# Optimization experiments

Measured on AMD Instinct MI355X. Metric: run time of the kernel, lower is better.

Reference implementation:

```python
"""Two layers of a hybrid decoder trunk with parallel head groups (Hymba-style).

Each layer is one conditioned mixer sub-layer with sandwich RMSNorm:
  (shift, scale, gate) = silu(c) @ W_ada + b_ada                       c: (BATCH, D_MODEL)
  h = RMSNorm_pre(x) * (1 + scale) + shift                             x: (BATCH, SEQ, D_MODEL)
  [x_rnn | g_rnn | x_pool | g_pool] = h @ W_in                         single combined input projection
  y_rnn  = RG-LRU(causal depthwise conv4(x_rnn)) * silu(g_rnn)         8 heads x 128
  y_pool = LayerScale(blockdiag(trailing multi-scale mean(x_pool) - x_pool)) * silu(g_pool)
                                                                       4 groups x 256, windows 2/4/8/16
  y = concat(y_rnn, y_pool) @ W_out                                    single output projection
  x = x + gate * RMSNorm_post(y)
All mixing is causal. Output: (BATCH, SEQ, D_MODEL).
"""
import jax
import jax.numpy as jnp
from jax import lax

D_MODEL = 1024
BATCH = 8
SEQ = 4096
DEPTH = 2

D_RNN = D_MODEL
D_POOL = D_MODEL
D_MIX = D_RNN + D_POOL
N_RNN_HEADS = 8
RNN_HEAD_DIM = D_RNN // N_RNN_HEADS
CONV_WIDTH = 4
LRU_C = 8.0
POOL_WINDOWS = (2, 4, 8, 16)
N_POOL_GROUPS = len(POOL_WINDOWS)
POOL_GROUP_DIM = D_POOL // N_POOL_GROUPS
NORM_EPS = 1e-6


def rmsnorm(x, g):
    xf = x.astype(jnp.float32)
    y = xf * lax.rsqrt(jnp.mean(xf * xf, axis=-1, keepdims=True) + NORM_EPS)
    return (y * g.astype(jnp.float32)).astype(x.dtype)


def causal_depthwise_conv(x, w, b):
    y = lax.conv_general_dilated(
        x, w[:, None, :].astype(x.dtype), window_strides=(1,),
        padding=[(CONV_WIDTH - 1, 0)],
        dimension_numbers=("NWC", "WIO", "NWC"),
        feature_group_count=x.shape[-1])
    return y + b


def rg_lru(x, w_a, b_a, w_x, b_x, lam):
    B, S, _ = x.shape
    xh = x.reshape(B, S, N_RNN_HEADS, RNN_HEAD_DIM)
    r = jax.nn.sigmoid(jnp.einsum("bshi,hij->bshj", xh, w_a) + b_a).reshape(B, S, D_RNN)
    i = jax.nn.sigmoid(jnp.einsum("bshi,hij->bshj", xh, w_x) + b_x).reshape(B, S, D_RNN)
    log_a = -LRU_C * r.astype(jnp.float32) * jax.nn.softplus(-lam.astype(jnp.float32))
    a = jnp.exp(log_a)
    mult = jnp.sqrt(-jnp.expm1(2.0 * log_a))
    u = mult * (i * x).astype(jnp.float32)

    def step(h, inp):
        a_t, u_t = inp
        h = a_t * h + u_t
        return h, h

    h0 = jnp.zeros((B, D_RNN), jnp.float32)
    _, hs = lax.scan(step, h0, (jnp.swapaxes(a, 0, 1), jnp.swapaxes(u, 0, 1)))
    return jnp.swapaxes(hs, 0, 1).astype(x.dtype)


def multi_scale_pool(x, w, b, scale):
    B, S, _ = x.shape
    xg = x.reshape(B, S, N_POOL_GROUPS, POOL_GROUP_DIM).astype(jnp.float32)
    cs = jnp.cumsum(xg, axis=1)
    t = jnp.arange(S)
    means = []
    for g, win in enumerate(POOL_WINDOWS):
        csg = cs[:, :, g]
        lagged = jnp.pad(csg, ((0, 0), (win, 0), (0, 0)))[:, :S]
        count = jnp.minimum(t + 1, win).astype(jnp.float32)[None, :, None]
        means.append((csg - lagged) / count)
    pooled = (jnp.stack(means, axis=2) - xg).astype(x.dtype)
    y = jnp.einsum("bsgi,gij->bsgj", pooled, w) + b
    return y.reshape(B, S, D_POOL) * scale


def setup_inputs(seed: int = 0) -> dict:
    key = jax.random.key(seed)
    ks = jax.random.split(key, 24)
    f32 = jnp.float32
    nrm = lambda k, shape, s: jax.random.normal(k, shape, f32) * s
    L = DEPTH
    x = jax.random.normal(ks[0], (BATCH, SEQ, D_MODEL), f32)
    c = jax.random.normal(ks[1], (BATCH, D_MODEL), f32)
    ada_w = nrm(ks[2], (L, D_MODEL, 3 * D_MODEL), 0.5 * D_MODEL ** -0.5)
    ada_b = nrm(ks[3], (L, 3 * D_MODEL), 0.01)
    pre_norm_g = 1.0 + nrm(ks[4], (L, D_MODEL), 0.05)
    w_in = nrm(ks[5], (L, D_MODEL, 2 * D_MIX), D_MODEL ** -0.5)
    conv_w = nrm(ks[6], (L, CONV_WIDTH, D_RNN), CONV_WIDTH ** -0.5)
    conv_b = nrm(ks[7], (L, D_RNN), 0.01)
    gate_a_w = nrm(ks[8], (L, N_RNN_HEADS, RNN_HEAD_DIM, RNN_HEAD_DIM), RNN_HEAD_DIM ** -0.5)
    gate_a_b = nrm(ks[9], (L, N_RNN_HEADS, RNN_HEAD_DIM), 0.01)
    gate_x_w = nrm(ks[10], (L, N_RNN_HEADS, RNN_HEAD_DIM, RNN_HEAD_DIM), RNN_HEAD_DIM ** -0.5)
    gate_x_b = nrm(ks[11], (L, N_RNN_HEADS, RNN_HEAD_DIM), 0.01)
    a_c = jax.random.uniform(ks[12], (L, D_RNN), f32, 0.9, 0.999)
    a0 = a_c ** (1.0 / LRU_C)
    lru_lambda = jnp.log(a0) - jnp.log1p(-a0)
    pool_w = nrm(ks[13], (L, N_POOL_GROUPS, POOL_GROUP_DIM, POOL_GROUP_DIM), POOL_GROUP_DIM ** -0.5)
    pool_b = nrm(ks[14], (L, N_POOL_GROUPS, POOL_GROUP_DIM), 0.01)
    pool_scale = jax.random.uniform(ks[15], (L, D_POOL), f32, 0.5, 1.5)
    w_out = nrm(ks[16], (L, D_MIX, D_MODEL), D_MIX ** -0.5)
    post_norm_g = 1.0 + nrm(ks[17], (L, D_MODEL), 0.05)
    return {"x": x, "c": c, "ada_w": ada_w, "ada_b": ada_b, "pre_norm_g": pre_norm_g,
            "w_in": w_in, "conv_w": conv_w, "conv_b": conv_b,
            "gate_a_w": gate_a_w, "gate_a_b": gate_a_b, "gate_x_w": gate_x_w, "gate_x_b": gate_x_b,
            "lru_lambda": lru_lambda, "pool_w": pool_w, "pool_b": pool_b, "pool_scale": pool_scale,
            "w_out": w_out, "post_norm_g": post_norm_g}


def reference(x, c, ada_w, ada_b, pre_norm_g, w_in, conv_w, conv_b,
              gate_a_w, gate_a_b, gate_x_w, gate_x_b, lru_lambda,
              pool_w, pool_b, pool_scale, w_out, post_norm_g):
    c_act = jax.nn.silu(c)
    for l in range(DEPTH):
        mod = c_act @ ada_w[l] + ada_b[l]
        shift, scale, gate = jnp.split(mod, 3, axis=-1)
        h = rmsnorm(x, pre_norm_g[l]) * (1.0 + scale[:, None, :]) + shift[:, None, :]
        proj = h @ w_in[l]
        x_rnn, g_rnn, x_pool, g_pool = jnp.split(
            proj, [D_RNN, 2 * D_RNN, 2 * D_RNN + D_POOL], axis=-1)
        u = causal_depthwise_conv(x_rnn, conv_w[l], conv_b[l])
        y_rnn = rg_lru(u, gate_a_w[l], gate_a_b[l], gate_x_w[l], gate_x_b[l],
                       lru_lambda[l]) * jax.nn.silu(g_rnn)
        y_pool = multi_scale_pool(x_pool, pool_w[l], pool_b[l], pool_scale[l]) * jax.nn.silu(g_pool)
        y = jnp.concatenate([y_rnn, y_pool], axis=-1) @ w_out[l]
        x = x + gate[:, None, :] * rmsnorm(y, post_norm_g[l])
    return x
```

## Files before the change

### kernel.hip

```cpp
#include <hip/hip_runtime.h>
#include <hip/hip_cooperative_groups.h>
#include <cstdio>
#include <cstdint>
namespace cg = cooperative_groups;
__device__ __forceinline__ int opaque_tid() { int t = threadIdx.x; asm volatile("" : "+v"(t)); return t; }
#if defined(__HIP_DEVICE_COMPILE__)
#pragma clang attribute push (__attribute__((target("no-packed-fp32-ops"))), apply_to = function)
#endif
__device__ __forceinline__ float u2f(unsigned x) { return __builtin_bit_cast(float, x); }
__device__ __forceinline__ float i2f(int x) { return __builtin_bit_cast(float, x); }
__device__ __forceinline__ int f2i(float x) { return __builtin_bit_cast(int, x); }
__device__ __forceinline__ int lane_id_() { return (int)__builtin_amdgcn_mbcnt_hi(~0u, __builtin_amdgcn_mbcnt_lo(~0u, 0u)); }
__device__ __forceinline__ float shfl_xor_(float v, int o) { return i2f(__builtin_amdgcn_ds_bpermute((lane_id_() ^ o) << 2, f2i(v))); }
__device__ __forceinline__ float row_last_(float v) { return i2f(__builtin_amdgcn_ds_bpermute((lane_id_() | 15) << 2, f2i(v))); }
__device__ __forceinline__ void sync_threads_() { __builtin_amdgcn_fence(__ATOMIC_RELEASE, "workgroup"); __builtin_amdgcn_s_barrier(); __builtin_amdgcn_fence(__ATOMIC_ACQUIRE, "workgroup"); }
namespace pg8 {
#define PG8_LAS __attribute__((address_space(3)))
typedef unsigned short bf16_t;
typedef short bf16x8 __attribute__((ext_vector_type(8)));
typedef float f32x4 __attribute__((ext_vector_type(4)));
typedef unsigned u32x4 __attribute__((ext_vector_type(4)));
constexpr int BM = 256, BK = 64, HALF = 128, HTB = HALF * BK * 2  , STAGE_BYTES = 8 * HTB, NXCD = 8, WGM = 8;

__host__ __device__ __forceinline__ int lds_byte(int r, int c) { const int st = (r >> 4) * 2 + (c >> 5), rr = r & 15, cc = c & 31, ob = rr * 64 + cc * 2; return st * 1024 + (ob ^ (((ob >> 9) & 1) << 5)); }
// ... 39 lines not shown
#pragma unroll
        for (int bj = 0; bj < 2; ++bj)
#pragma unroll
            for (int n = 0; n < 2; ++n) bv[bj][n] = bias ? *(const f32x4*)(bias + bcol0 + bj * HALF + 4 * n) : (f32x4){0.f, 0.f, 0.f, 0.f};
#pragma unroll
        for (int ai = 0; ai < 2; ++ai)
#pragma unroll
            for (int m = 0; m < 4; ++m) { bf16_t* rowp = base + (size_t)(row0 + ai * HALF + m * 16) * ldc + col0;
#pragma unroll
                for (int bj = 0; bj < 2; ++bj) { f32x4 v0 = acc[ai][bj][m][0] + bv[bj][0], v1 = acc[ai][bj][m][1] + bv[bj][1];
                    if (ACT == 1) { f32x2 a = gelu_pk((f32x2){v0[0], v0[1]}), b = gelu_pk((f32x2){v0[2], v0[3]}), c = gelu_pk((f32x2){v1[0], v1[1]}), d = gelu_pk((f32x2){v1[2], v1[3]});
                        v0 = (f32x4){a.x, a.y, b.x, b.y}; v1 = (f32x4){c.x, c.y, d.x, d.y}; }
                    v0 = v0 * sc; v1 = v1 * sc; u32x4 w; w.x = cvt_pk_bf16(v0[0], v0[1]); w.y = cvt_pk_bf16(v0[2], v0[3]); w.z = cvt_pk_bf16(v1[0], v1[1]); w.w = cvt_pk_bf16(v1[2], v1[3]);
                    *(u32x4*)(rowp + bj * HALF) = w; } }
    }
};
template <class Epi, class Sched, bool ALIGN_EPI = false, bool SP2 = false>
__device__ __forceinline__ void gemm_phase(PG8_LAS unsigned char* lds, const Gemm g, const Sched& S, const Epi& E) {
    const int tid = opaque_tid(), wid = __builtin_amdgcn_readfirstlane(tid >> 6), lane = tid & 63, wr = wid >> 2, wc = wid & 3, fr = lane & 15, fq = lane >> 4;
    const int K = g.K, nt = K / BK;
    unsigned voffA[2], voffB[2];
#pragma unroll
    for (int i = 0; i < 2; ++i) { int R, C; stage_rc(tid * 16 + i * 8192, R, C); const int Rb = Epi::PERM ? ((R & ~31) + perm32(R & 31)) : R;
        voffA[i] = (unsigned)(R * K + C) * 2u; voffB[i] = (unsigned)(Rb * K + C) * 2u; }
    const size_t kstep = (size_t)(BK * 2);
    const size_t hstep = (size_t)HALF * K * 2;
    const size_t tstep = 2 * hstep;
    const unsigned ldsw = (unsigned)wid * 1024u;
    const int aoff = lds_byte(wr * 64 + fr, fq * 8), boff = lds_byte(wc * 32 + fr, fq * 8);
#define PG8_SA(b, h) (((b) * 2 + (h)) * HTB)
#define PG8_SB(b, h) ((4 + (b) * 2 + (h)) * HTB)
#define PG8_STAGE(bufoff, gbase, voff) do { _Pragma("unroll") for (int _i = 0; _i < 2; ++_i) \
        __builtin_amdgcn_global_load_lds((const unsigned*)((const char*)(gbase) + (voff)[_i]), (PG8_LAS unsigned*)(lds + (bufoff) + ldsw + _i * 8192), 16, 0, 0); } while (0)
#define PG8_LDA(dst, b, h) do { _Pragma("unroll") for (int m = 0; m < 4; ++m) _Pragma("unroll") for (int k = 0; k < 2; ++k) dst[m][k] = *(const PG8_LAS bf16x8*)(lds + PG8_SA(b, h) + aoff + m * 2048 + k * 1024); } while (0)
#define PG8_LDB(dst, b, h) do { _Pragma("unroll") for (int n = 0; n < 2; ++n) _Pragma("unroll") for (int k = 0; k < 2; ++k) dst[n][k] = *(const PG8_LAS bf16x8*)(lds + PG8_SB(b, h) + boff + n * 2048 + k * 1024); } while (0)
#define PG8_MMA(ai, bj, At, Bt) do { __builtin_amdgcn_s_setprio(1); _Pragma("unroll") for (int m = 0; m < 4; ++m) _Pragma("unroll") for (int n = 0; n < 2; ++n) _Pragma("unroll") for (int k = 0; k < 2; ++k) \
        acc[ai][bj][m][n] = __builtin_amdgcn_mfma_f32_16x16x32_bf16(Bt[n][k], At[m][k], acc[ai][bj][m][n], 0, 0, 0); __builtin_amdgcn_s_setprio(0); } while (0)
#define PG8_WAIT_V(n) asm volatile("s_waitcnt vmcnt(" #n ")" ::: "memory")
#define PG8_WAIT_L(n) asm volatile("s_waitcnt lgkmcnt(" #n ")" ::: "memory")
#define PG8_BAR __builtin_amdgcn_s_barrier()
#define PG8_SCHED __builtin_amdgcn_sched_barrier(0)
    Unit cur, nxt; int ui = 0;
    if (!S.next(0, cur)) return;
    f32x4 acc[2][2][4][2];
#pragma unroll
    for (int a = 0; a < 2; ++a)
#pragma unroll
        for (int b = 0; b < 2; ++b)
#pragma unroll
            for (int m = 0; m < 4; ++m)
#pragma unroll
                for (int n = 0; n < 2; ++n) acc[a][b][m][n] = (f32x4){0.f, 0.f, 0.f, 0.f};
    bf16x8 At[4][2], B0[2][2], B1[2][2];
    const char* cA = (const char*)g.A + (size_t)cur.pm * tstep; const char* cB = (const char*)g.Bt + (size_t)cur.pn * tstep;
    S.a_ready(cur);
    if constexpr (SP2) {
        PG8_STAGE(PG8_SB(0, 0), cB, voffB); PG8_STAGE(PG8_SB(0, 1), cB + hstep, voffB); PG8_STAGE(PG8_SA(0, 0), cA, voffA); PG8_STAGE(PG8_SA(0, 1), cA + hstep, voffA);
        if (wr == 1) PG8_BAR;
        PG8_WAIT_V(2); PG8_BAR;
        PG8_STAGE(PG8_SB(1, 0), cB + kstep, voffB); PG8_STAGE(PG8_SA(1, 0), cA + kstep, voffA); PG8_STAGE(PG8_SB(1, 1), cB + hstep + kstep, voffB);
        PG8_WAIT_V(6); PG8_BAR;
    } else {
        PG8_STAGE(PG8_SB(0, 0), cB, voffB); PG8_STAGE(PG8_SA(0, 0), cA, voffA); PG8_STAGE(PG8_SB(0, 1), cB + hstep, voffB); PG8_STAGE(PG8_SA(0, 1), cA + hstep, voffA);
        if (wr == 1) PG8_BAR;
        PG8_WAIT_V(4); PG8_BAR;
        PG8_STAGE(PG8_SB(1, 0), cB + kstep, voffB); PG8_STAGE(PG8_SA(1, 0), cA + kstep, voffA); PG8_STAGE(PG8_SB(1, 1), cB + hstep + kstep, voffB);
        PG8_WAIT_V(6); PG8_BAR;
    }
    for (;;) {
        const bool has_next = S.next(ui + 1, nxt);
        const char* nA = has_next ? (const char*)g.A + (size_t)nxt.pm * tstep : cA; const char* nB = has_next ? (const char*)g.Bt + (size_t)nxt.pn * tstep : cB;
        for (int t = 0; t < nt; t += 2) {
            const bool last = (t == nt - 2);
            const char* a1 = cA + (size_t)(t + 1) * kstep;
            const char* a2 = last ? nA : cA + (size_t)(t + 2) * kstep; const char* b2 = last ? nB : cB + (size_t)(t + 2) * kstep;
            const char* a3 = a2 + kstep; const char* b3 = b2 + kstep;
            if (last && has_next) S.a_ready(nxt);
            if constexpr (SP2) {
            PG8_LDB(B0, 0, 0); PG8_LDB(B1, 0, 1); PG8_SCHED; PG8_LDA(At, 0, 0); PG8_STAGE(PG8_SA(1, 1), a1 + hstep, voffA);
            PG8_WAIT_V(8); PG8_WAIT_L(0); PG8_BAR; PG8_MMA(0, 0, At, B0); PG8_MMA(0, 1, At, B1); PG8_BAR; PG8_SCHED;
            PG8_LDA(At, 0, 1); PG8_STAGE(PG8_SB(0, 0), b2, voffB); PG8_STAGE(PG8_SB(0, 1), b2 + hstep, voffB); PG8_STAGE(PG8_SA(0, 0), a2, voffA);
            PG8_WAIT_V(8); PG8_WAIT_L(0); PG8_BAR; PG8_MMA(1, 0, At, B0); PG8_MMA(1, 1, At, B1); PG8_BAR; PG8_SCHED;
            PG8_LDB(B0, 1, 0); PG8_LDB(B1, 1, 1); PG8_SCHED; PG8_LDA(At, 1, 0); PG8_STAGE(PG8_SA(0, 1), a2 + hstep, voffA);
            PG8_WAIT_V(8); PG8_WAIT_L(0); PG8_BAR; PG8_MMA(0, 0, At, B0); PG8_MMA(0, 1, At, B1); PG8_BAR; PG8_SCHED;
            PG8_LDA(At, 1, 1); PG8_STAGE(PG8_SB(1, 0), b3, voffB); PG8_STAGE(PG8_SB(1, 1), b3 + hstep, voffB); PG8_STAGE(PG8_SA(1, 0), a3, voffA);
            PG8_WAIT_V(8); PG8_WAIT_L(0); PG8_BAR; PG8_MMA(1, 0, At, B0); PG8_MMA(1, 1, At, B1); PG8_BAR; PG8_SCHED;
            } else {
            PG8_LDB(B0, 0, 0); PG8_SCHED; PG8_LDA(At, 0, 0); PG8_STAGE(PG8_SA(1, 1), a1 + hstep, voffA);
            PG8_WAIT_L(8); PG8_BAR; PG8_WAIT_L(0); PG8_MMA(0, 0, At, B0); PG8_BAR; PG8_SCHED;
            PG8_LDB(B1, 0, 1); PG8_STAGE(PG8_SB(0, 0), b2, voffB);
            PG8_BAR; PG8_WAIT_L(0); PG8_MMA(0, 1, At, B1); PG8_BAR;
            PG8_LDA(At, 0, 1); PG8_STAGE(PG8_SA(0, 0), a2, voffA);
            PG8_BAR; PG8_WAIT_L(0); PG8_MMA(1, 0, At, B0); PG8_BAR; PG8_SCHED;
            PG8_STAGE(PG8_SB(0, 1), b2 + hstep, voffB);
            PG8_WAIT_V(6); PG8_BAR; PG8_MMA(1, 1, At, B1); PG8_BAR;
            PG8_LDB(B0, 1, 0); PG8_SCHED; PG8_LDA(At, 1, 0); PG8_STAGE(PG8_SA(0, 1), a2 + hstep, voffA);
            PG8_WAIT_L(8); PG8_BAR; PG8_WAIT_L(0); PG8_MMA(0, 0, At, B0); PG8_BAR; PG8_SCHED;
            PG8_LDB(B1, 1, 1); PG8_STAGE(PG8_SB(1, 0), b3, voffB);
            PG8_BAR; PG8_WAIT_L(0); PG8_MMA(0, 1, At, B1); PG8_BAR;
            PG8_LDA(At, 1, 1); PG8_STAGE(PG8_SA(1, 0), a3, voffA);
            PG8_BAR; PG8_WAIT_L(0); PG8_MMA(1, 0, At, B0); PG8_BAR; PG8_SCHED;
            PG8_STAGE(PG8_SB(1, 1), b3 + hstep, voffB);
            PG8_WAIT_V(6); PG8_BAR; PG8_MMA(1, 1, At, B1); PG8_BAR;
            }
        }
        if constexpr (ALIGN_EPI) { if (wr == 0) PG8_BAR; }
        if constexpr (!Epi::AFTER_DRAIN) { E(acc, cur, wr, wc, fr, fq); S.done(cur); }
        if (!has_next) break;
#pragma unroll
        for (int a = 0; a < 2; ++a)
#pragma unroll
            for (int b = 0; b < 2; ++b)
#pragma unroll
                for (int m = 0; m < 4; ++m)
#pragma unroll
                    for (int n = 0; n < 2; ++n) acc[a][b][m][n] = (f32x4){0.f, 0.f, 0.f, 0.f};
        cur = nxt; cA = nA; cB = nB; ++ui;
        if constexpr (ALIGN_EPI) { if (wr == 1) PG8_BAR; }
    }
    PG8_WAIT_V(0);
    if constexpr (!ALIGN_EPI) { if (wr == 0) PG8_BAR; }
    PG8_BAR;
    if constexpr (Epi::AFTER_DRAIN) { E.fused(acc, cur, wr, wc, fr, fq, lds, wid, lane); S.done(cur); }
#undef PG8_SA
#undef PG8_SB
#undef PG8_STAGE
#undef PG8_LDA
#undef PG8_LDB
#undef PG8_MMA
#undef PG8_WAIT_V
#undef PG8_WAIT_L
#undef PG8_BAR
#undef PG8_SCHED
}
}
#ifndef PG8_SP2
#define PG8_SP2 true
#endif
#ifndef PG8_ALIGN
#define PG8_ALIGN true
#endif
#ifndef MK_N_LAUNCHES
#define MK_N_LAUNCHES 1
#endif

constexpr int NB = 8, SEQ = 4096, D = 1024, T = NB * SEQ, NPROJ = 4096, DMIX = 2048;
constexpr int PSTR = 1024; constexpr size_t PSEG = (size_t)T * 1024;
constexpr int NPH = 10;
constexpr float EPS = 1e-6f;
constexpr size_t MiB = 1u << 20;
constexpr size_t WS_WIN = 0, WS_WOUT = 16 * MiB, WS_GW = 24 * MiB, WS_PW = 25 * MiB, WS_MOD = 26 * MiB;
constexpr size_t WS_H = 32 * MiB, WS_YCAT = 96 * MiB, WS_PROJ = 224 * MiB, WS_Y = WS_PROJ, WS_U = WS_H, WS_END = 480 * MiB;
constexpr size_t WS_CTL = 28 * MiB, CTL_BYTES = 16384;
constexpr int LDS_BYTES = 147456, LDS_BST_OFF = 131072 + 64;

#define LAS __attribute__((address_space(3)))
typedef unsigned short bf16;
typedef float f32x4 __attribute__((ext_vector_type(4)));
typedef float f32x2 __attribute__((ext_vector_type(2)));
typedef unsigned u32x4 __attribute__((ext_vector_type(4)));
typedef unsigned u32x2 __attribute__((ext_vector_type(2)));
typedef short bf16x8 __attribute__((ext_vector_type(8)));

struct Args { const float* in[18]; float* out; unsigned char* ws; int ph_lo, ph_hi; };

__device__ __forceinline__ unsigned pk2(float lo, float hi) { return pg8::cvt_pk_bf16(lo, hi); }
__device__ __forceinline__ float bflo(unsigned w) { return u2f(w << 16); }
__device__ __forceinline__ float bfhi(unsigned w) { return u2f(w & 0xffff0000u); }
template <int CTRL> __device__ __forceinline__ float dpp_mov_(float v) { return i2f(__builtin_amdgcn_update_dpp(0, f2i(v), CTRL, 0xf, 0xf, true)); }
__device__ __forceinline__ float wave_sum(float v) {
    v += dpp_mov_<0xB1>(v);
    v += dpp_mov_<0x4E>(v);
    v += dpp_mov_<0x141>(v);
    v += dpp_mov_<0x140>(v);
    const float r0 = i2f(__builtin_amdgcn_readlane(f2i(v), 0)), r1 = i2f(__builtin_amdgcn_readlane(f2i(v), 16));
    const float r2 = i2f(__builtin_amdgcn_readlane(f2i(v), 32)), r3 = i2f(__builtin_amdgcn_readlane(f2i(v), 48));
    return (r0 + r1) + (r2 + r3);
}
__device__ __forceinline__ float sigmoidf_(float x) { return 1.0f / (1.0f + __expf(-x)); }
__device__ __forceinline__ float siluf_(float x) { return x / (1.0f + __expf(-x)); }

__device__ __forceinline__ void transpose_tile(const float* W, int K, int N, bf16* WT, LAS float* scr, int k0, int n0, int drow, int lane, float wscale = 1.0f) {
    {
        f32x4 v[8];
#pragma unroll
        for (int i = 0; i < 8; ++i) v[i] = *(const f32x4*)(W + (size_t)(k0 + (lane >> 3) + 8 * i) * N + n0 + (lane & 7) * 4);
#pragma unroll
        for (int i = 0; i < 8; ++i) { LAS float* d = scr + ((lane >> 3) + 8 * i) * 33 + (lane & 7) * 4; d[0] = v[i].x * wscale; d[1] = v[i].y * wscale; d[2] = v[i].z * wscale; d[3] = v[i].w * wscale; }
    }
    asm volatile("s_waitcnt lgkmcnt(0)" ::: "memory");
    const int c = lane & 7;
#pragma unroll
    for (int j = 0; j < 4; ++j) { const int n = (lane >> 3) + 8 * j; const LAS float* s = scr + (8 * c) * 33 + n;
        u32x4 o; o.x = pk2(s[0 * 33], s[1 * 33]); o.y = pk2(s[2 * 33], s[3 * 33]); o.z = pk2(s[4 * 33], s[5 * 33]); o.w = pk2(s[6 * 33], s[7 * 33]);
        *(u32x4*)(WT + (size_t)(drow + n) * K + k0 + 8 * c) = o; }
    asm volatile("s_waitcnt lgkmcnt(0)" ::: "memory");
}
__device__ __forceinline__ void transpose_item(const float* W, int K, int N, bf16* WT, LAS float* scr, int item, int lane) {
    const int nblk = N / 32, kb = item / nblk, nb = item % nblk;
    transpose_tile(W, K, N, WT, scr, 64 * kb, 32 * nb, 32 * nb, lane);
}

__device__ __forceinline__ void phase_prep(const Args& a, LAS unsigned char* lds) {
    const int tid = opaque_tid(), lane = tid & 63, wv = tid >> 6;
    const int G = gridDim.x;
    unsigned char* ws = a.ws;
    {
        LAS float* sc = (LAS float*)lds;
        LAS float* red = (LAS float*)(lds + 32768);
        const float* c = a.in[1]; const float* ada_w = a.in[2]; const float* ada_b = a.in[3];
        float* MOD = (float*)(ws + WS_MOD);
        if ((int)blockIdx.x < 192) {
            for (int i = tid; i < 8192; i += 512) sc[i] = siluf_(c[i]);
            sync_threads_();
            for (int unit = blockIdx.x; unit < 192; unit += G) {
                const int l = unit / 96, cb = (unit % 96) * 32, cl = tid & 31, ks = tid >> 5;
                const float* wp = ada_w + (size_t)l * 1024 * 3072 + (size_t)(ks * 64) * 3072 + cb + cl;
                float acc[8];
#pragma unroll
                for (int b = 0; b < 8; ++b) acc[b] = 0.f;
#pragma unroll 16
                for (int k = 0; k < 64; ++k) { const float w = wp[(size_t)k * 3072];
#pragma unroll
                    for (int b = 0; b < 8; ++b) acc[b] += sc[b * 1024 + ks * 64 + k] * w; }
#pragma unroll
                for (int b = 0; b < 8; ++b) red[(ks * 8 + b) * 32 + cl] = acc[b];
                sync_threads_();
                if (tid < 256) { const int b = tid >> 5; float s = 0.f;
#pragma unroll
                    for (int k2 = 0; k2 < 16; ++k2) s += red[(k2 * 8 + b) * 32 + cl];
                    MOD[(l * 8 + b) * 3072 + cb + cl] = s + ada_b[l * 3072 + cb + cl]; }
                sync_threads_();
            }
        }
        sync_threads_();
    }
    {
        LAS float* scr = (LAS float*)(lds + wv * 16384);
        const int gw = blockIdx.x * 8 + wv, NGW = G * 8;
        constexpr int I_IN = (1024 / 64) * (4096 / 32), I_OUT = (2048 / 64) * (1024 / 32);
        for (int it = gw; it < 2 * (I_IN + I_OUT); it += NGW) {
            int r = it;
            if (r < 2 * I_IN) { const int l = r / I_IN; r -= l * I_IN;
                transpose_item(a.in[5] + (size_t)l * 1024 * 4096, 1024, 4096, (bf16*)(ws + WS_WIN) + (size_t)l * 4096 * 1024, scr, r, lane); }
            else { r -= 2 * I_IN; const int l = r / I_OUT; r -= l * I_OUT;
                transpose_item(a.in[16] + (size_t)l * 2048 * 1024, 2048, 1024, (bf16*)(ws + WS_WOUT) + (size_t)l * 1024 * 2048, scr, r, lane); }
        }
    }
    {
        LAS float* scr = (LAS float*)(lds + wv * 16384);
        const int gw = blockIdx.x * 8 + wv, NGW = G * 8;
        bf16* GWp = (bf16*)(ws + WS_GW); bf16* PWp = (bf16*)(ws + WS_PW);
        for (int it = NGW - 1 - gw; it < 512; it += NGW) {
            if (it < 256) { const int lh = it >> 4, r = it & 15, gate = r >> 3, kb = (r >> 2) & 1, q = r & 3;
                transpose_tile((gate ? a.in[10] : a.in[8]) + (size_t)lh * 128 * 128, 128, 128, GWp + (size_t)lh * 4 * 64 * 128, scr, 64 * kb, 32 * q, q * 64 + gate * 32, lane, -1.4426950408889634f); }
            else { const int r = it - 256, lg = r >> 5, kb = (r >> 3) & 3, nb = r & 7;
                transpose_tile(a.in[13] + (size_t)lg * 256 * 256, 256, 256, PWp + (size_t)lg * 256 * 256, scr, 64 * kb, 32 * nb, 32 * nb, lane); }
        }
    }
}

constexpr int RPW = 4;
__device__ __forceinline__ void phase_h0(const Args& a) {
    const int tid = opaque_tid(), lane = tid & 63, wv = tid >> 6;
    const int gw = blockIdx.x * 8 + wv, NGW = gridDim.x * 8;
    const float* x = a.in[0]; const float* g = a.in[4]; const float* MOD = (const float*)(a.ws + WS_MOD);
    bf16* H = (bf16*)(a.ws + WS_H);
    const int WPB = NGW / NB, b = gw / WPB, wq = gw % WPB;
    const float* sh = MOD + (size_t)b * 3072; const float* scl = sh + 1024;
    f32x4 A1[4], SH[4];
#pragma unroll
    for (int j = 0; j < 4; ++j) { const int col = 4 * lane + 256 * j; A1[j] = *(const f32x4*)(g + col) * (*(const f32x4*)(scl + col) + 1.0f); SH[j] = *(const f32x4*)(sh + col); }
    for (int mr = wq * RPW; mr < SEQ; mr += WPB * RPW) {
        const int m0 = b * SEQ + mr;
        f32x4 v[RPW][4];
#pragma unroll
        for (int r = 0; r < RPW; ++r) { const f32x4* xr = (const f32x4*)(x + (size_t)(m0 + r) * D) + lane;
#pragma unroll
            for (int j = 0; j < 4; ++j) v[r][j] = __builtin_nontemporal_load(xr + 64 * j); }
#pragma unroll
        for (int r = 0; r < RPW; ++r) {
            float ss = 0.f;
#pragma unroll
            for (int j = 0; j < 4; ++j) ss += (v[r][j].x * v[r][j].x + v[r][j].y * v[r][j].y) + (v[r][j].z * v[r][j].z + v[r][j].w * v[r][j].w);
            const float rstd = 1.0f / __builtin_sqrtf(wave_sum(ss) * (1.0f / D) + EPS);
            u32x2* o = (u32x2*)(H + (size_t)(m0 + r) * D) + lane;
#pragma unroll
            for (int j = 0; j < 4; ++j) {
                const f32x4 rr = (v[r][j] * rstd) * A1[j] + SH[j];
                u32x2 w; w.x = pk2(rr.x, rr.y); w.y = pk2(rr.z, rr.w); o[64 * j] = w; }
        }
    }
}

template <int l> __device__ __forceinline__ void phase_post(const Args& a) {
    const int tid = opaque_tid(), lane = tid & 63, wv = tid >> 6;
    const int gw = blockIdx.x * 8 + wv, NGW = gridDim.x * 8;
    const float* xin = (l == 0) ? a.in[0] : a.out; float* out = a.out;
    const bf16* Y = (const bf16*)(a.ws + WS_Y); bf16* H = (bf16*)(a.ws + WS_H);
    const float* MOD = (const float*)(a.ws + WS_MOD);
    const float* gpost = a.in[17] + l * D; const float* gpre = a.in[4] + (l + 1) * D;
    const int WPB = NGW / NB, b = gw / WPB, wq = gw % WPB;
    const float* gate = MOD + (size_t)(l * 8 + b) * 3072 + 2048;
    const float* sh = MOD + (size_t)(8 + b) * 3072; const float* scl = sh + 1024;
    f32x4 GP[4], A1[4], SH[4];
#pragma unroll
    for (int j = 0; j < 4; ++j) { const int col = 4 * lane + 256 * j; GP[j] = *(const f32x4*)(gate + col) * *(const f32x4*)(gpost + col);
        if (l == 0) { A1[j] = *(const f32x4*)(gpre + col) * (*(const f32x4*)(scl + col) + 1.0f); SH[j] = *(const f32x4*)(sh + col); } }
    for (int mr = wq * RPW; mr < SEQ; mr += WPB * RPW) {
        const int m0 = b * SEQ + mr;
        f32x4 xv[RPW][4]; u32x2 yw[RPW][4];
#pragma unroll
        for (int r = 0; r < RPW; ++r) { const f32x4* xr = (const f32x4*)(xin + (size_t)(m0 + r) * D) + lane; const u32x2* yr = (const u32x2*)(Y + (size_t)(m0 + r) * D) + lane;
#pragma unroll
            for (int j = 0; j < 4; ++j) { xv[r][j] = xr[64 * j]; yw[r][j] = yr[64 * j]; } }
#pragma unroll
        for (int r = 0; r < RPW; ++r) {
            f32x4 yv[4]; float ss = 0.f;
#pragma unroll
            for (int j = 0; j < 4; ++j) { const u32x2 w = yw[r][j]; yv[j] = (f32x4){bflo(w.x), bfhi(w.x), bflo(w.y), bfhi(w.y)};
                ss += (yv[j].x * yv[j].x + yv[j].y * yv[j].y) + (yv[j].z * yv[j].z + yv[j].w * yv[j].w); }
            const float rstd = 1.0f / __builtin_sqrtf(wave_sum(ss) * (1.0f / D) + EPS);
            float ss2 = 0.f;
#pragma unroll
            for (int j = 0; j < 4; ++j) { const int col = 4 * lane + 256 * j;
                const f32x4 xn = xv[r][j] + (yv[j] * rstd) * GP[j];
                xv[r][j] = xn;
                if (l == 0) *((f32x4*)(out + (size_t)(m0 + r) * D + col)) = xn;
                else __builtin_nontemporal_store(xn, (f32x4*)(out + (size_t)(m0 + r) * D + col));
                ss2 += (xn.x * xn.x + xn.y * xn.y) + (xn.z * xn.z + xn.w * xn.w); }
            if (l == 0) {
                const float rstd2 = 1.0f / __builtin_sqrtf(wave_sum(ss2) * (1.0f / D) + EPS);
                u32x2* o = (u32x2*)(H + (size_t)(m0 + r) * D) + lane;
#pragma unroll
                for (int j = 0; j < 4; ++j) {
                    const f32x4 rr = (xv[r][j] * rstd2) * A1[j] + SH[j];
                    u32x2 w; w.x = pk2(rr.x, rr.y); w.y = pk2(rr.z, rr.w); o[64 * j] = w; }
            }
        }
    }
}
#define XB_TMO      128
#define XB_XCNT(j)  (256  + 64 * (j))
#define XB_XSUB(j)  (1280 + 64 * (j))
#define XB_XGEN(j)  (2304 + 64 * (j))
#define XB_TOP      3328
#define XB_TOPGEN   3392
#define XCD_BAR_WORDS 3456
#define XB_SPIN_CAP (1u << 18)

__device__ __forceinline__ unsigned xb_ld(unsigned* p)              { return __hip_atomic_load(p, __ATOMIC_RELAXED, __HIP_MEMORY_SCOPE_AGENT); }
__device__ __forceinline__ unsigned xb_add(unsigned* p, unsigned v) { return __hip_atomic_fetch_add(p, v, __ATOMIC_RELAXED, __HIP_MEMORY_SCOPE_AGENT); }
__device__ __forceinline__ unsigned xb_xcc_id() { return (unsigned)__builtin_amdgcn_s_getreg((3 << 11) | 20) & 0xFu; }
#define XB_SPIN(cond, bar) do { unsigned _sp = 0; while (cond) { __builtin_amdgcn_s_sleep(1); \
    if ((++_sp & 255u) == 0u) { if (xb_ld(&(bar)[XB_TMO])) break; if (_sp > XB_SPIN_CAP) { xb_add(&(bar)[XB_TMO], 1u); break; } } } } while (0)

struct XcdBarrier {
    unsigned* bar; unsigned x;
    volatile LAS unsigned* st;
};

__device__ __forceinline__ XcdBarrier xcd_barrier_post(unsigned* bar, volatile LAS unsigned* st) {
    XcdBarrier b; b.bar = bar; b.x = xb_xcc_id(); b.st = st;
    if (threadIdx.x == 0) (void)xb_add(&bar[XB_XCNT(b.x)], 1u);
    return b;
}
__device__ __forceinline__ void xcd_barrier_complete(unsigned* bar, unsigned x, unsigned& nloc, unsigned& nx) {
    const unsigned G = gridDim.x * gridDim.y * gridDim.z;
    unsigned sum, cnt, mine, sp = 0u;
    for (;;) {
        sum = 0u; cnt = 0u; mine = 0u;
#pragma unroll
        for (unsigned j = 0; j < 16; ++j) { const unsigned c = xb_ld(&bar[XB_XCNT(j)]); sum += c; cnt += (c > 0u) ? 1u : 0u; mine = (j == x) ? c : mine; }
        if (sum == G) break;
        __builtin_amdgcn_s_sleep(1);
        if ((++sp & 255u) == 0u) { if (xb_ld(&bar[XB_TMO])) break; if (sp > XB_SPIN_CAP) { xb_add(&bar[XB_TMO], 1u); break; } }
    }
    nloc = mine > 0u ? mine : 1u; nx = cnt > 0u ? cnt : 1u;
}

__device__ __forceinline__ void xcd_barrier(const XcdBarrier& b) {
    asm volatile("s_waitcnt vmcnt(0)" ::: "memory");
    sync_threads_();
    if (threadIdx.x == 0) {
        unsigned* bar = b.bar;
        __builtin_amdgcn_s_waitcnt(0);
        unsigned nloc = b.st[0], nx = b.st[1];
        if (nloc == 0u) { xcd_barrier_complete(bar, b.x, nloc, nx); b.st[0] = nloc; b.st[1] = nx; }
        const unsigned old = xb_add(&bar[XB_XSUB(b.x)], 1u);
        const unsigned gen = old / nloc;
        if (old + 1u == (gen + 1u) * nloc) {
            __builtin_amdgcn_fence(__ATOMIC_RELEASE, "agent");
            asm volatile("s_waitcnt vmcnt(0)" ::: "memory");
            const unsigned og = xb_add(&bar[XB_TOP], 1u);
            const unsigned tg = og / nx;
            if (og + 1u == (tg + 1u) * nx) xb_add(&bar[XB_TOPGEN], 1u);
            else XB_SPIN(xb_ld(&bar[XB_TOPGEN]) == tg, bar);
            __builtin_amdgcn_fence(__ATOMIC_ACQUIRE, "agent");
            xb_add(&bar[XB_XGEN(b.x)], 1u);
            asm volatile("s_waitcnt vmcnt(0)" ::: "memory");
        } else {
            XB_SPIN(xb_ld(&bar[XB_XGEN(b.x)]) == gen, bar);
            __builtin_amdgcn_fence(__ATOMIC_ACQUIRE, "agent");
            asm volatile("s_waitcnt vmcnt(0)" ::: "memory");
        }
    }
    sync_threads_();
}

#define LDS_BARRIER() do { asm volatile("s_waitcnt lgkmcnt(0)" ::: "memory"); __builtin_amdgcn_s_barrier(); asm volatile("" ::: "memory"); } while (0)
constexpr int XROW = 272;
constexpr int CROW = 132;
constexpr int R_XT = 0, R_UT = 35840, R_AT = 70656, R_VT = 87552, R_EP = 104448, R_CWT = 105472, R_GT = 108032, R_YT = 116736;
template <int D> __device__ __forceinline__ float dpp_row_shr(float old, float src) {
    return i2f(__builtin_amdgcn_update_dpp(f2i(old), f2i(src), 0x110 | D, 0xf, 0xf, false)); }
__device__ __forceinline__ float softplus_small_(float e) { return (e < 0.03f) ? e * (1.0f + e * (-0.5f + e * (0.33333334f + e * (-0.25f + e * 0.2f)))) : __builtin_logf(1.0f + e); }
__device__ __forceinline__ float fast_sigmoid(float x) { return __builtin_amdgcn_rcpf(1.0f + __builtin_amdgcn_exp2f(-1.4426950408889634f * x)); }
__device__ __forceinline__ void rnn_unit(const Args& a, int l, int u, LAS unsigned char* lds) {
    const int tid = opaque_tid(), lane = tid & 63, wv = tid >> 6, fr = lane & 15, fq = lane >> 4;
    const int xcd = u & 7, jj = u >> 3, q = jj & 3, bh = (jj >> 2) * 8 + xcd, b = bh >> 3, h = bh & 7;
    const bf16* PROJ = (const bf16*)(a.ws + WS_PROJ); bf16* YCAT = (bf16*)(a.ws + WS_YCAT);
    const bf16* xr_base = PROJ + 0 * PSEG + (size_t)(b * SEQ) * PSTR + h * 128;
    const bf16* gr_base = PROJ + 1 * PSEG + (size_t)(b * SEQ) * PSTR + h * 128 + q * 32;
    bf16* y_base = YCAT + (size_t)(b * SEQ) * DMIX + h * 128 + q * 32;
    LAS unsigned char* XT = lds + R_XT; LAS unsigned char* UT = lds + R_UT;
    LAS float* AT = (LAS float*)(lds + R_AT); LAS float* VT = (LAS float*)(lds + R_VT);
    LAS unsigned char* GT = lds + R_GT; LAS unsigned char* YT = lds + R_YT;
    const int io_tk = tid >> 2, io_cq = tid & 3;
    const int ck = tid & 15, tg = tid >> 4;
    LAS float* CWT = (LAS float*)(lds + R_CWT);
    for (int i = tid; i < 640; i += 512) { const int r = i >> 7, c = i & 127;
        CWT[i] = (r < 4) ? a.in[6][(size_t)l * 4 * 1024 + r * 1024 + h * 128 + c] : a.in[7][(size_t)l * 1024 + h * 128 + c]; }
    bf16x8 Wf[4][4];
    {
        const bf16* gwp = (const bf16*)(a.ws + WS_GW) + (size_t)((l * 8 + h) * 4 + q) * 64 * 128;
#pragma unroll
        for (int nb = 0; nb < 4; ++nb)
#pragma unroll
            for (int kb = 0; kb < 4; ++kb) Wf[nb][kb] = *(const bf16x8*)(gwp + (nb * 16 + fr) * 128 + kb * 32 + fq * 8);
    }
    LAS float* EP = (LAS float*)(lds + R_EP);
    if (tid < 96) {
        const int r = tid >> 5, c = tid & 31, ch = h * 128 + q * 32 + c; float v;
        if (r == 0) v = -1.4426950408889634f * a.in[9][l * 1024 + ch];
        else if (r == 1) v = -1.4426950408889634f * a.in[11][l * 1024 + ch];
        else v = 8.0f * 1.4426950408889634f * softplus_small_(__builtin_expf(-a.in[12][l * 1024 + ch]));
        EP[r * 32 + c] = v;
    }
    u32x4 pf[4], pfh = (u32x4){0u, 0u, 0u, 0u};
#pragma unroll
    for (int i = 0; i < 4; ++i) { const int id = tid + 512 * i, row = id >> 4, cc = id & 15; pf[i] = *(const u32x4*)(xr_base + (size_t)row * PSTR + cc * 8); }
    u32x4 gpf = *(const u32x4*)(gr_base + (size_t)io_tk * PSTR + io_cq * 8);
    const int sc_ci = lane >> 4, sc_sg = lane & 15, sc_c = wv * 4 + sc_ci;
    float hcar = 0.f;
#pragma unroll
    for (int i = 0; i < 4; ++i) { const int id = tid + 512 * i, row = id >> 4, cc = id & 15; *(LAS u32x4*)(XT + (3 + row) * XROW + cc * 16) = pf[i]; }
    if (tid < 48) *(LAS u32x4*)(XT + (tid >> 4) * XROW + (tid & 15) * 16) = pfh;
    for (int tile = 0; tile < SEQ / 128; ++tile) {
        const int t0 = tile * 128;
        LDS_BARRIER();
        {
            const int t0n = (tile + 1 < SEQ / 128) ? t0 + 128 : t0;
#pragma unroll
            for (int i = 0; i < 4; ++i) { const int id = tid + 512 * i, row = id >> 4, cc = id & 15; pf[i] = *(const u32x4*)(xr_base + (size_t)(t0n + row) * PSTR + cc * 8); }
            if (tid < 48) pfh = *(const u32x4*)(xr_base + (size_t)(t0n - 3 + (tid >> 4)) * PSTR + (tid & 15) * 8);
        }
        {
            {
                unsigned short yv_[8];
#pragma unroll
                for (int e = 0; e < 8; ++e) yv_[e] = *(const LAS unsigned short*)(YT + (io_cq * 8 + e) * XROW + io_tk * 2);
                u32x4 w; w.x = yv_[0] | ((unsigned)yv_[1] << 16); w.y = yv_[2] | ((unsigned)yv_[3] << 16); w.z = yv_[4] | ((unsigned)yv_[5] << 16); w.w = yv_[6] | ((unsigned)yv_[7] << 16);
                *(u32x4*)(y_base + (size_t)((tile > 0 ? t0 - 128 : 0) + io_tk) * DMIX + io_cq * 8) = w;
            }
            const unsigned gwv[4] = {gpf.x, gpf.y, gpf.z, gpf.w};
#pragma unroll
            for (int e2 = 0; e2 < 4; ++e2) { *(LAS unsigned short*)(GT + (io_cq * 8 + 2 * e2) * XROW + io_tk * 2) = (unsigned short)(gwv[e2] & 0xffffu);
                *(LAS unsigned short*)(GT + (io_cq * 8 + 2 * e2 + 1) * XROW + io_tk * 2) = (unsigned short)(gwv[e2] >> 16); }
            const int t1 = (tile + 1 < SEQ / 128) ? t0 + 128 : t0;
            gpf = *(const u32x4*)(gr_base + (size_t)(t1 + io_tk) * PSTR + io_cq * 8);
        }
        {
            f32x2 o[4][4], cw[4][4];
            {
                const f32x4 b0 = *(const LAS f32x4*)(CWT + 4 * 128 + ck * 8), b1 = *(const LAS f32x4*)(CWT + 4 * 128 + ck * 8 + 4);
#pragma unroll
                for (int i = 0; i < 4; ++i) { o[i][0] = (f32x2){b0.x, b0.y}; o[i][1] = (f32x2){b0.z, b0.w}; o[i][2] = (f32x2){b1.x, b1.y}; o[i][3] = (f32x2){b1.z, b1.w}; }
            }
#pragma unroll
            for (int k = 0; k < 4; ++k) { const f32x4 w0 = *(const LAS f32x4*)(CWT + k * 128 + ck * 8), w1 = *(const LAS f32x4*)(CWT + k * 128 + ck * 8 + 4);
                cw[k][0] = (f32x2){w0.x, w0.y}; cw[k][1] = (f32x2){w0.z, w0.w}; cw[k][2] = (f32x2){w1.x, w1.y}; cw[k][3] = (f32x2){w1.z, w1.w}; }
#pragma unroll
            for (int r = 0; r < 7; ++r) {
                const u32x4 w = *(const LAS u32x4*)(XT + (tg * 4 + r) * XROW + ck * 16);
                const f32x2 xv[4] = {(f32x2){bflo(w.x), bfhi(w.x)}, (f32x2){bflo(w.y), bfhi(w.y)}, (f32x2){bflo(w.z), bfhi(w.z)}, (f32x2){bflo(w.w), bfhi(w.w)}};
#pragma unroll
                for (int i = 0; i < 4; ++i) { const int k = r - i; if (k >= 0 && k < 4) {
#pragma unroll
                    for (int e = 0; e < 4; ++e) o[i][e] = __builtin_elementwise_fma(cw[k][e], xv[e], o[i][e]); } }
            }
#pragma unroll
            for (int i = 0; i < 4; ++i) { u32x4 w; w.x = pk2(o[i][0].x, o[i][0].y); w.y = pk2(o[i][1].x, o[i][1].y); w.z = pk2(o[i][2].x, o[i][2].y); w.w = pk2(o[i][3].x, o[i][3].y);
                *(LAS u32x4*)(UT + (tg * 4 + i) * XROW + ck * 16) = w; }
        }
        asm volatile("s_waitcnt lgkmcnt(0)" ::: "memory");
        {
            f32x4 acc[4];
#pragma unroll
            for (int nb = 0; nb < 4; ++nb) acc[nb] = (f32x4){0.f, 0.f, 0.f, 0.f};
#pragma unroll
            for (int kb = 0; kb < 4; ++kb) { const bf16x8 uf = *(const LAS bf16x8*)(UT + (wv * 16 + fr) * XROW + kb * 64 + fq * 16);
#pragma unroll
                for (int nb = 0; nb < 4; ++nb) acc[nb] = __builtin_amdgcn_mfma_f32_16x16x32_bf16(Wf[nb][kb], uf, acc[nb], 0, 0, 0); }
            const int tk = wv * 16 + fr;
#pragma unroll
            for (int nb2 = 0; nb2 < 2; ++nb2) {
                const int c0 = nb2 * 16 + 4 * fq;
                const u32x2 uw = *(const LAS u32x2*)(UT + tk * XROW + (q * 32 + c0) * 2);
                const f32x4 uu = (f32x4){bflo(uw.x), bfhi(uw.x), bflo(uw.y), bfhi(uw.y)};
                const f32x4 ra = acc[nb2] + *(const LAS f32x4*)(EP + c0), rx = acc[nb2 + 2] + *(const LAS f32x4*)(EP + 32 + c0), sp8 = *(const LAS f32x4*)(EP + 64 + c0);
#pragma unroll
                for (int e = 0; e < 4; ++e) { const float r = __builtin_amdgcn_rcpf(1.0f + __builtin_amdgcn_exp2f(ra[e])), ig = __builtin_amdgcn_rcpf(1.0f + __builtin_amdgcn_exp2f(rx[e]));
                    const float av = __builtin_amdgcn_exp2f(-r * sp8[e]);
                    const float m2 = __builtin_fmaxf(__builtin_fmaf(-av, av, 1.0f), 0.f);
                    *(LAS f32x2*)(AT + ((c0 + e) * CROW + tk) * 2) = (f32x2){av, __builtin_amdgcn_sqrtf(m2) * (ig * uu[e])}; }
            }
        }
        LDS_BARRIER();
        {
            const LAS f32x4* avp = (const LAS f32x4*)(AT + (sc_c * CROW + sc_sg * 8) * 2);
            const f32x4 q0 = avp[0], q1 = avp[1], q2 = avp[2], q3 = avp[3];
            const float av[8] = {q0.x, q0.z, q1.x, q1.z, q2.x, q2.z, q3.x, q3.z}, vv[8] = {q0.y, q0.w, q1.y, q1.w, q2.y, q2.w, q3.y, q3.w};
            float hl[8], pp[8]; float hcur = 0.f, pcur = 1.f;
#pragma unroll
            for (int j = 0; j < 8; ++j) { hcur = __builtin_fmaf(av[j], hcur, vv[j]); pcur *= av[j]; hl[j] = hcur; pp[j] = pcur; }
            float P = pcur, H = hcur;
            { float Pp = dpp_row_shr<1>(1.f, P), Hp = dpp_row_shr<1>(0.f, H); H = __builtin_fmaf(P, Hp, H); P *= Pp;
              Pp = dpp_row_shr<2>(1.f, P); Hp = dpp_row_shr<2>(0.f, H); H = __builtin_fmaf(P, Hp, H); P *= Pp;
              Pp = dpp_row_shr<4>(1.f, P); Hp = dpp_row_shr<4>(0.f, H); H = __builtin_fmaf(P, Hp, H); P *= Pp;
              Pp = dpp_row_shr<8>(1.f, P); Hp = dpp_row_shr<8>(0.f, H); H = __builtin_fmaf(P, Hp, H); P *= Pp; }
            const float Pe = dpp_row_shr<1>(1.f, P), He = dpp_row_shr<1>(0.f, H);
            const float carry = __builtin_fmaf(Pe, hcar, He);
            const float hend = __builtin_fmaf(P, hcar, H);
            hcar = row_last_(hend);
            const u32x4 gq = *(const LAS u32x4*)(GT + sc_c * XROW + sc_sg * 16);
            const float gvv[8] = {bflo(gq.x), bfhi(gq.x), bflo(gq.y), bfhi(gq.y), bflo(gq.z), bfhi(gq.z), bflo(gq.w), bfhi(gq.w)};
            float yy[8];
#pragma unroll
            for (int j = 0; j < 8; ++j) { const float hv = __builtin_fmaf(pp[j], carry, hl[j]); yy[j] = hv * gvv[j] * fast_sigmoid(gvv[j]); }
            u32x4 yw_; yw_.x = pk2(yy[0], yy[1]); yw_.y = pk2(yy[2], yy[3]); yw_.z = pk2(yy[4], yy[5]); yw_.w = pk2(yy[6], yy[7]);
            *(LAS u32x4*)(YT + sc_c * XROW + sc_sg * 16) = yw_;
        }
#pragma unroll
        for (int i = 0; i < 4; ++i) { const int id = tid + 512 * i, row = id >> 4, cc = id & 15; *(LAS u32x4*)(XT + (3 + row) * XROW + cc * 16) = pf[i]; }
        if (tid < 48) *(LAS u32x4*)(XT + (tid >> 4) * XROW + (tid & 15) * 16) = pfh;
    }
    LDS_BARRIER();
    {
        unsigned short yv_[8];
#pragma unroll
        for (int e = 0; e < 8; ++e) yv_[e] = *(const LAS unsigned short*)(YT + (io_cq * 8 + e) * XROW + io_tk * 2);
        u32x4 w; w.x = yv_[0] | ((unsigned)yv_[1] << 16); w.y = yv_[2] | ((unsigned)yv_[3] << 16); w.z = yv_[4] | ((unsigned)yv_[5] << 16); w.w = yv_[6] | ((unsigned)yv_[7] << 16);
        *(u32x4*)(y_base + (size_t)(SEQ - 128 + io_tk) * DMIX + io_cq * 8) = w;
    }
    LDS_BARRIER();
}

constexpr int PROW = 528;
constexpr int R_XP = 0, R_PT = 42240;
template <int g> __device__ __forceinline__ void pool_units(const Args& a, int l, int u, LAS unsigned char* lds) {
    const int tid = opaque_tid(), lane = tid & 63, wv = tid >> 6, fr = lane & 15, fq = lane >> 4;
    const int bi = u >> 2; constexpr int win = 2 << g;
    const bf16* PROJ = (const bf16*)(a.ws + WS_PROJ); bf16* YCAT = (bf16*)(a.ws + WS_YCAT);
    LAS unsigned char* XP = lds + R_XP; LAS unsigned char* PT = lds + R_PT;
    const bf16* pw = (const bf16*)(a.ws + WS_PW) + (size_t)(l * 4 + g) * 256 * 256;
    bf16x8 Wf[2][8];
#pragma unroll
    for (int nb = 0; nb < 2; ++nb)
#pragma unroll
        for (int kb = 0; kb < 8; ++kb) Wf[nb][kb] = *(const bf16x8*)(pw + (size_t)(wv * 32 + 8 * (fr >> 2) + 4 * nb + (fr & 3)) * 256 + kb * 32 + fq * 8);
    f32x4 pb[2], ps[2];
#pragma unroll
    for (int nb = 0; nb < 2; ++nb) { const int n = wv * 32 + 8 * fq + 4 * nb;
        pb[nb] = *(const f32x4*)(a.in[14] + (size_t)l * 1024 + g * 256 + n); ps[nb] = *(const f32x4*)(a.in[15] + (size_t)l * 1024 + g * 256 + n); }
    const int ck = tid & 31, tg = tid >> 5;
    u32x4 pf[4], hal;
    const int hr = tid >> 5, hc = tid & 31;
    {
        const int tile = bi * 8, b = tile >> 6, t0 = (tile & 63) * 64;
        const bf16* xp_base = PROJ + 2 * PSEG + (size_t)(b * SEQ) * PSTR + g * 256;
#pragma unroll
        for (int i = 0; i < 4; ++i) { const int id = tid + 512 * i, row = id >> 5, cc = id & 31; pf[i] = *(const u32x4*)(xp_base + (size_t)(t0 + row) * PSTR + cc * 8); }
        const int th = t0 - 16 + hr;
        const u32x4 hv = *(const u32x4*)(xp_base + (size_t)(th < 0 ? 0 : th) * PSTR + hc * 8); hal = (th < 0) ? (u32x4){0u, 0u, 0u, 0u} : hv;
    }
#pragma unroll
    for (int i = 0; i < 4; ++i) { const int id = tid + 512 * i, row = id >> 5, cc = id & 31; *(LAS u32x4*)(XP + (16 + row) * PROW + cc * 16) = pf[i]; }
    *(LAS u32x4*)(XP + hr * PROW + hc * 16) = hal;
    u32x4 gp[4];
    {
        const int tile = bi * 8, b = tile >> 6, t0 = (tile & 63) * 64;
        const bf16* gp_base0 = PROJ + 3 * PSEG + (size_t)(b * SEQ) * PSTR + g * 256;
#pragma unroll
        for (int tb = 0; tb < 4; ++tb)
        { gp[tb] = *(const u32x4*)(gp_base0 + (size_t)(t0 + tb * 16 + fr) * PSTR + wv * 32 + 8 * fq);
                asm volatile("" : "+v"(gp[tb])); }
    }
    for (int it = 0; it < 8; ++it) {
        const int tile = bi * 8 + it, b = tile >> 6, t0 = (tile & 63) * 64;
        bf16* y_base = YCAT + (size_t)(b * SEQ) * DMIX + 1024 + g * 256;
        LDS_BARRIER();
        {
            const int tile2 = bi * 8 + ((it + 1 < 8) ? it + 1 : it), b2 = tile2 >> 6, t02 = (tile2 & 63) * 64;
            const bf16* xp_base = PROJ + 2 * PSEG + (size_t)(b2 * SEQ) * PSTR + g * 256;
#pragma unroll
            for (int i = 0; i < 4; ++i) { const int id = tid + 512 * i, row = id >> 5, cc = id & 31; pf[i] = *(const u32x4*)(xp_base + (size_t)(t02 + row) * PSTR + cc * 8); }
        }
        hal = *(const LAS u32x4*)(XP + (64 + hr) * PROW + hc * 16);
        u32x4 gpn[4];
        {
            const int tile2 = bi * 8 + ((it + 1 < 8) ? it + 1 : it), b2 = tile2 >> 6, t02 = (tile2 & 63) * 64;
            const bf16* gp_base2 = PROJ + 3 * PSEG + (size_t)(b2 * SEQ) * PSTR + g * 256;
#pragma unroll
            for (int tb = 0; tb < 4; ++tb)
                gpn[tb] = *(const u32x4*)(gp_base2 + (size_t)(t02 + tb * 16 + fr) * PSTR + wv * 32 + 8 * fq);
        }
        {
            float s[8];
#pragma unroll
            for (int e = 0; e < 8; ++e) s[e] = 0.f;
            const int r0 = tg * 4 + 16;
#pragma unroll
            for (int r = r0 - win + 1; r < r0; ++r) { const u32x4 w = *(const LAS u32x4*)(XP + r * PROW + ck * 16);
                s[0] += bflo(w.x); s[1] += bfhi(w.x); s[2] += bflo(w.y); s[3] += bfhi(w.y); s[4] += bflo(w.z); s[5] += bfhi(w.z); s[6] += bflo(w.w); s[7] += bfhi(w.w); }
#pragma unroll
            for (int i = 0; i < 4; ++i) {
                const u32x4 w = *(const LAS u32x4*)(XP + (r0 + i) * PROW + ck * 16);
                const float xv[8] = {bflo(w.x), bfhi(w.x), bflo(w.y), bfhi(w.y), bflo(w.z), bfhi(w.z), bflo(w.w), bfhi(w.w)};
                const int t = t0 + tg * 4 + i; const float inv = __builtin_amdgcn_rcpf((float)((t + 1 < win) ? (t + 1) : win));
                float p[8];
#pragma unroll
                for (int e = 0; e < 8; ++e) { s[e] += xv[e]; p[e] = __builtin_fmaf(s[e], inv, -xv[e]); }
                u32x4 o; o.x = pk2(p[0], p[1]); o.y = pk2(p[2], p[3]); o.z = pk2(p[4], p[5]); o.w = pk2(p[6], p[7]);
                *(LAS u32x4*)(PT + (tg * 4 + i) * PROW + ck * 16) = o;
                const u32x4 wo = *(const LAS u32x4*)(XP + (r0 + i - win + 1) * PROW + ck * 16);
                s[0] -= bflo(wo.x); s[1] -= bfhi(wo.x); s[2] -= bflo(wo.y); s[3] -= bfhi(wo.y); s[4] -= bflo(wo.z); s[5] -= bfhi(wo.z); s[6] -= bflo(wo.w); s[7] -= bfhi(wo.w);
            }
        }
        LDS_BARRIER();
#pragma unroll
        for (int tb = 0; tb < 4; ++tb) {
            f32x4 acc[2] = {(f32x4){0.f, 0.f, 0.f, 0.f}, (f32x4){0.f, 0.f, 0.f, 0.f}};
#pragma unroll
            for (int kb = 0; kb < 8; ++kb) { const bf16x8 pfm = *(const LAS bf16x8*)(PT + (tb * 16 + fr) * PROW + kb * 64 + fq * 16);
#pragma unroll
                for (int nb = 0; nb < 2; ++nb) acc[nb] = __builtin_amdgcn_mfma_f32_16x16x32_bf16(Wf[nb][kb], pfm, acc[nb], 0, 0, 0); }
// ... 116 lines not shown
```

Baseline: 1.218 ms.

## Compute causal depthwise conv4 with MFMA using banded weight matrices in LDS

Replaces the scalar FMA causal depthwise convolution in the RG-LRU unit with bf16 MFMA instructions. A banded, block-sparse weight layout (taps spread over 16x32 fragments) is built once in a new LDS region, and the conv output is accumulated from bias and written back as bf16. This moves VALU work onto matrix units, at the cost of a mostly zero padded weight operand, bf16 rounding of the conv weights, and an extra LDS region plus a barrier. The block-state offset is also moved to the end of LDS to make room.

After: 1.216 ms. Within noise of the previous version (-0.2%).

```diff
diff --git a/kernel.hip b/kernel.hip
--- a/kernel.hip
+++ b/kernel.hip
@@ -215,7 +215,7 @@
 constexpr size_t WS_WIN = 0, WS_WOUT = 16 * MiB, WS_GW = 24 * MiB, WS_PW = 25 * MiB, WS_MOD = 26 * MiB;
 constexpr size_t WS_H = 32 * MiB, WS_YCAT = 96 * MiB, WS_PROJ = 224 * MiB, WS_Y = WS_PROJ, WS_U = WS_H, WS_END = 480 * MiB;
 constexpr size_t WS_CTL = 28 * MiB, CTL_BYTES = 16384;
-constexpr int LDS_BYTES = 147456, LDS_BST_OFF = 131072 + 64;
+constexpr int LDS_BYTES = 147456, LDS_BST_OFF = 147456 - 64;
 
 #define LAS __attribute__((address_space(3)))
 typedef unsigned short bf16;
@@ -474,10 +474,13 @@
 #define LDS_BARRIER() do { asm volatile("s_waitcnt lgkmcnt(0)" ::: "memory"); __builtin_amdgcn_s_barrier(); asm volatile("" ::: "memory"); } while (0)
 constexpr int XROW = 272;
 constexpr int CROW = 132;
-constexpr int R_XT = 0, R_UT = 35840, R_AT = 70656, R_VT = 87552, R_EP = 104448, R_CWT = 105472, R_GT = 108032, R_YT = 116736;
+constexpr int R_XT = 0, R_UT = 35840, R_AT = 70656, R_VT = 87552, R_EP = 104448, R_CWT = 105472, R_GT = 108032, R_YT = 116736, R_AW = 125440;
+constexpr int R_DUMMY_ = 0;
 template <int D> __device__ __forceinline__ float dpp_row_shr(float old, float src) {
     return i2f(__builtin_amdgcn_update_dpp(f2i(old), f2i(src), 0x110 | D, 0xf, 0xf, false)); }
 __device__ __forceinline__ float softplus_small_(float e) { return (e < 0.03f) ? e * (1.0f + e * (-0.5f + e * (0.33333334f + e * (-0.25f + e * 0.2f)))) : __builtin_logf(1.0f + e); }
+typedef __bf16 bf16x2_t_ __attribute__((ext_vector_type(2)));
+__device__ __forceinline__ unsigned cvtpk_s(float lo, float hi) { const f32x2 v = {lo, hi}; const bf16x2_t_ b = __builtin_convertvector(v, bf16x2_t_); return __builtin_bit_cast(unsigned, b); }
 __device__ __forceinline__ float fast_sigmoid(float x) { return __builtin_amdgcn_rcpf(1.0f + __builtin_amdgcn_exp2f(-1.4426950408889634f * x)); }
 __device__ __forceinline__ void rnn_unit(const Args& a, int l, int u, LAS unsigned char* lds) {
     const int tid = opaque_tid(), lane = tid & 63, wv = tid >> 6, fr = lane & 15, fq = lane >> 4;
@@ -490,10 +493,19 @@
     LAS float* AT = (LAS float*)(lds + R_AT); LAS float* VT = (LAS float*)(lds + R_VT);
     LAS unsigned char* GT = lds + R_GT; LAS unsigned char* YT = lds + R_YT;
     const int io_tk = tid >> 2, io_cq = tid & 3;
-    const int ck = tid & 15, tg = tid >> 4;
-    LAS float* CWT = (LAS float*)(lds + R_CWT);
-    for (int i = tid; i < 640; i += 512) { const int r = i >> 7, c = i & 127;
-        CWT[i] = (r < 4) ? a.in[6][(size_t)l * 4 * 1024 + r * 1024 + h * 128 + c] : a.in[7][(size_t)l * 1024 + h * 128 + c]; }
+    LAS float* CB = (LAS float*)(lds + R_CWT);
+    if (tid < 128) CB[tid] = a.in[7][(size_t)l * 1024 + h * 128 + tid];
+    {
+        LAS unsigned char* AW = lds + R_AW;
+#pragma unroll
+        for (int rep = 0; rep < 2; ++rep) { const int id = tid + 512 * rep, ln = id & 63, hh = (id >> 6) & 1, cb = id >> 7, i = ln & 15, tap = ln >> 4;
+            u32x4 v = (u32x4){0u, 0u, 0u, 0u};
+            if ((i >> 3) == hh) { const unsigned wb = pk2(a.in[6][(size_t)l * 4 * 1024 + tap * 1024 + h * 128 + cb * 16 + i], 0.f) & 0xffffu;
+                const unsigned wsh = (i & 1) ? (wb << 16) : wb; const int d = (i & 7) >> 1;
+                v.x = (d == 0) ? wsh : 0u; v.y = (d == 1) ? wsh : 0u; v.z = (d == 2) ? wsh : 0u; v.w = (d == 3) ? wsh : 0u; }
+            *(LAS u32x4*)(AW + id * 16) = v; }
+    }
+    LDS_BARRIER();
     bf16x8 Wf[4][4];
     {
         const bf16* gwp = (const bf16*)(a.ws + WS_GW) + (size_t)((l * 8 + h) * 4 + q) * 64 * 128;
@@ -544,27 +556,26 @@
             gpf = *(const u32x4*)(gr_base + (size_t)(t1 + io_tk) * PSTR + io_cq * 8);
         }
         {
-            f32x2 o[4][4], cw[4][4];
-            {
-                const f32x4 b0 = *(const LAS f32x4*)(CWT + 4 * 128 + ck * 8), b1 = *(const LAS f32x4*)(CWT + 4 * 128 + ck * 8 + 4);
-#pragma unroll
-                for (int i = 0; i < 4; ++i) { o[i][0] = (f32x2){b0.x, b0.y}; o[i][1] = (f32x2){b0.z, b0.w}; o[i][2] = (f32x2){b1.x, b1.y}; o[i][3] = (f32x2){b1.z, b1.w}; }
+            const LAS unsigned char* AW = lds + R_AW;
+#pragma unroll
+            for (int g4 = 0; g4 < 2; ++g4) {
+                f32x4 acc[4]; bf16x8 xb[4][2], aw[4][2];
+#pragma unroll
+                for (int c = 0; c < 4; ++c) { const int cb = g4 * 4 + c;
+                    acc[c] = *(const LAS f32x4*)(CB + cb * 16 + 4 * fq);
+#pragma unroll
+                    for (int hh = 0; hh < 2; ++hh) {
+                        xb[c][hh] = *(const LAS bf16x8*)(XT + (wv * 16 + fr + fq) * XROW + (cb * 2 + hh) * 16);
+                        aw[c][hh] = *(const LAS bf16x8*)(AW + ((cb * 2 + hh) * 64 + lane) * 16); } }
+#pragma unroll
+                for (int hh = 0; hh < 2; ++hh)
+#pragma unroll
+                    for (int c = 0; c < 4; ++c) acc[c] = __builtin_amdgcn_mfma_f32_16x16x32_bf16(aw[c][hh], xb[c][hh], acc[c], 0, 0, 0);
+#pragma unroll
+                for (int c = 0; c < 4; ++c) { const int cb = g4 * 4 + c;
+                    u32x2 o; o.x = cvtpk_s(acc[c][0], acc[c][1]); o.y = cvtpk_s(acc[c][2], acc[c][3]);
+                    *(LAS u32x2*)(UT + (wv * 16 + fr) * XROW + (cb * 16 + 4 * fq) * 2) = o; }
             }
-#pragma unroll
-            for (int k = 0; k < 4; ++k) { const f32x4 w0 = *(const LAS f32x4*)(CWT + k * 128 + ck * 8), w1 = *(const LAS f32x4*)(CWT + k * 128 + ck * 8 + 4);
-                cw[k][0] = (f32x2){w0.x, w0.y}; cw[k][1] = (f32x2){w0.z, w0.w}; cw[k][2] = (f32x2){w1.x, w1.y}; cw[k][3] = (f32x2){w1.z, w1.w}; }
-#pragma unroll
-            for (int r = 0; r < 7; ++r) {
-                const u32x4 w = *(const LAS u32x4*)(XT + (tg * 4 + r) * XROW + ck * 16);
-                const f32x2 xv[4] = {(f32x2){bflo(w.x), bfhi(w.x)}, (f32x2){bflo(w.y), bfhi(w.y)}, (f32x2){bflo(w.z), bfhi(w.z)}, (f32x2){bflo(w.w), bfhi(w.w)}};
-#pragma unroll
-                for (int i = 0; i < 4; ++i) { const int k = r - i; if (k >= 0 && k < 4) {
-#pragma unroll
-                    for (int e = 0; e < 4; ++e) o[i][e] = __builtin_elementwise_fma(cw[k][e], xv[e], o[i][e]); } }
-            }
-#pragma unroll
-            for (int i = 0; i < 4; ++i) { u32x4 w; w.x = pk2(o[i][0].x, o[i][0].y); w.y = pk2(o[i][1].x, o[i][1].y); w.z = pk2(o[i][2].x, o[i][2].y); w.w = pk2(o[i][3].x, o[i][3].y);
-                *(LAS u32x4*)(UT + (tg * 4 + i) * XROW + ck * 16) = w; }
         }
         asm volatile("s_waitcnt lgkmcnt(0)" ::: "memory");
         {
```
